# Optimization experiments

Measured on AMD Instinct MI355X. Metric: run time of the kernel, lower is better.

Reference implementation:

```python
import math
import jax
import jax.numpy as jnp
from jax import lax

D_MODEL = 2048
BATCH = 4
SEQ = 2048
DEPTH = 1
DEC_BATCH = 128
DEC_SEQ = 4
PAST_LEN = 16384

MIX_A = D_MODEL // 2
MIX_B = D_MODEL - MIX_A
GDN_HEADS = 8
GDN_DK = MIX_A // GDN_HEADS
GDN_DV = MIX_A // GDN_HEADS
QK_W = GDN_HEADS * GDN_DK
QKV_W = 2 * QK_W + GDN_HEADS * GDN_DV
CONV_W = 4
CHUNK = 64
POOL_WINDOWS = (2, 4, 8, 16)
POOL_GROUPS = len(POOL_WINDOWS)
POOL_CH = MIX_B // POOL_GROUPS
POOL_BUF = max(POOL_WINDOWS) - 1
N_MEM = 256
X_HEADS = 4
X_HEAD_DIM = D_MODEL // X_HEADS
EPS = 1e-6
COL_ZA = QKV_W
COL_A = COL_ZA + GDN_HEADS * GDN_DV
COL_B = COL_A + GDN_HEADS
COL_U = COL_B + GDN_HEADS
COL_ZB = COL_U + MIX_B
IN_COLS = COL_ZB + MIX_B


def rmsnorm(x, g):
    xf = x.astype(jnp.float32)
    y = xf * lax.rsqrt(jnp.mean(xf * xf, axis=-1, keepdims=True) + EPS) * g.astype(jnp.float32)
    return y.astype(x.dtype)


def l2norm(x):
    xf = x.astype(jnp.float32)
    return xf * lax.rsqrt(jnp.sum(xf * xf, axis=-1, keepdims=True) + EPS)


def short_conv(x, buf, w):
    t_len = x.shape[1]
    ext = jnp.concatenate([buf.astype(x.dtype), x], axis=1)
    y = sum(ext[:, j:j + t_len] * w[j] for j in range(CONV_W))
    return jax.nn.silu(y), ext[:, ext.shape[1] - (CONV_W - 1):]


def gated_delta_rule(q, k, v, g, beta, s0, chunk):
    bsz, t_len, n_h, _ = q.shape
    dv = v.shape[-1]
    n_c = t_len // chunk

    def blocks(a):
        a = a.astype(jnp.float32).reshape((bsz, n_c, chunk, n_h) + a.shape[3:])
        return jnp.moveaxis(a, (1, 3), (0, 2))

    qc, kc, vc, bc = blocks(q), blocks(k), blocks(v), blocks(beta)
    gc = jnp.cumsum(blocks(g), axis=-1)
    kb = kc * bc[..., None]
    vb = vc * bc[..., None]
    idx = jnp.arange(chunk)
    incl = idx[:, None] >= idx[None, :]
    strict = idx[:, None] > idx[None, :]
    diff = gc[..., :, None] - gc[..., None, :]
    decay_incl = jnp.exp(jnp.where(incl, diff, -jnp.inf))
    decay_strict = jnp.where(strict, decay_incl, 0.0)
    low = jnp.einsum('nbhik,nbhjk->nbhij', kb, kc) * decay_strict
    eye = jnp.eye(chunk, dtype=jnp.float32)
    t_inv = lax.linalg.triangular_solve(low + eye, jnp.broadcast_to(eye, low.shape),
                                        left_side=True, lower=True, unit_diagonal=True)
    u = jnp.einsum('nbhij,nbhjv->nbhiv', t_inv, vb)
    w = jnp.einsum('nbhij,nbhjk->nbhik', t_inv, kb * jnp.exp(gc)[..., None])
    a_intra = jnp.einsum('nbhik,nbhjk->nbhij', qc, kc) * decay_incl

    def step(s, xs):
        q_, k_, u_, w_, g_, a_ = xs
        v_new = u_ - jnp.einsum('bhck,bhkv->bhcv', w_, s)
        o = (jnp.einsum('bhck,bhkv->bhcv', q_ * jnp.exp(g_)[..., None], s)
             + jnp.einsum('bhij,bhjv->bhiv', a_, v_new))
        g_last = g_[..., -1]
        k_dec = k_ * jnp.exp(g_last[..., None] - g_)[..., None]
        s = s * jnp.exp(g_last)[..., None, None] + jnp.einsum('bhck,bhcv->bhkv', k_dec, v_new)
        return s, o

    s_fin, o = lax.scan(step, s0.astype(jnp.float32), (qc, kc, u, w, gc, a_intra))
    o = jnp.moveaxis(o, (0, 2), (1, 3)).reshape(bsz, t_len, n_h, dv)
    return o, s_fin


def multiscale_pool(u, buf, pos0, pool_w, pool_scale):
    bsz, t_len, c = u.shape
    ext = jnp.concatenate([buf.astype(u.dtype), u], axis=1)
    cs = jnp.cumsum(ext.astype(jnp.float32), axis=1)
    cs = jnp.concatenate([jnp.zeros((bsz, 1, c), jnp.float32), cs], axis=1)
    pos = pos0 + jnp.arange(t_len)
    outs = []
    for gi, win in enumerate(POOL_WINDOWS):
        sl = slice(gi * POOL_CH, (gi + 1) * POOL_CH)
        hi = cs[:, POOL_BUF + 1:POOL_BUF + 1 + t_len, sl]
        lo = cs[:, POOL_BUF + 1 - win:POOL_BUF + 1 - win + t_len, sl]
        cnt = jnp.minimum(win, pos + 1).astype(jnp.float32)[None, :, None]
        d = (hi - lo) / cnt - u[:, :, sl].astype(jnp.float32)
        outs.append(jnp.einsum('btc,cd->btd', d.astype(u.dtype), pool_w[gi]))
    y = jnp.concatenate(outs, axis=-1) * pool_scale
    return y, ext[:, ext.shape[1] - POOL_BUF:]


def memory_kv(mem, norm_mem, w_ck, w_cv):
    bsz, n_mem, _ = mem.shape
    hm = rmsnorm(mem, norm_mem)
    mk = (hm @ w_ck).reshape(bsz, n_mem, X_HEADS, X_HEAD_DIM)
    mv = (hm @ w_cv).reshape(bsz, n_mem, X_HEADS, X_HEAD_DIM)
    return mk, mv


def hybrid_layer(x, mem_k, mem_v, s0, conv_buf, pool_buf, pos0, chunk,
                 norm_mix, w_in, conv_w, a_log, dt_bias, gdn_norm, pool_w, pool_scale, w_out,
                 norm_cross, w_cq, w_co):
    bsz, t_len, _ = x.shape
    h = rmsnorm(x, norm_mix)
    proj = h @ w_in
    qkv, conv_new = short_conv(proj[..., :QKV_W], conv_buf, conv_w)
    q = l2norm(qkv[..., :QK_W].reshape(bsz, t_len, GDN_HEADS, GDN_DK)) * (GDN_DK ** -0.5)
    k = l2norm(qkv[..., QK_W:2 * QK_W].reshape(bsz, t_len, GDN_HEADS, GDN_DK))
    v = qkv[..., 2 * QK_W:].reshape(bsz, t_len, GDN_HEADS, GDN_DV)
    z_a = proj[..., COL_ZA:COL_A].reshape(bsz, t_len, GDN_HEADS, GDN_DV)
    beta = jax.nn.sigmoid(proj[..., COL_B:COL_U].astype(jnp.float32))
    g = -jnp.exp(a_log.astype(jnp.float32)) * jax.nn.softplus(
        proj[..., COL_A:COL_B].astype(jnp.float32) + dt_bias.astype(jnp.float32))
    o, s_new = gated_delta_rule(q, k, v, g, beta, s0, chunk)
    o_a = (rmsnorm(o.astype(x.dtype), gdn_norm) * jax.nn.silu(z_a)).reshape(bsz, t_len, MIX_A)
    pooled, pool_new = multiscale_pool(proj[..., COL_U:COL_ZB], pool_buf, pos0, pool_w, pool_scale)
    o_b = pooled * jax.nn.silu(proj[..., COL_ZB:])
    x = x + jnp.concatenate([o_a, o_b], axis=-1) @ w_out
    h2 = rmsnorm(x, norm_cross)
    qx = (h2 @ w_cq).reshape(bsz, t_len, X_HEADS, X_HEAD_DIM)
    scores = jnp.einsum('bthd,bmhd->bhtm', qx, mem_k).astype(jnp.float32) * (X_HEAD_DIM ** -0.5)
    probs = jax.nn.softmax(scores, axis=-1).astype(x.dtype)
    ctx = jnp.einsum('bhtm,bmhd->bthd', probs, mem_v).reshape(bsz, t_len, D_MODEL)
    x = x + ctx @ w_co
    return x, s_new, conv_new, pool_new


def setup_inputs(seed: int = 0) -> dict:
    key = jax.random.key(seed)
    ks = jax.random.split(key, 26)
    f32 = jnp.float32
    n_l = DEPTH

    def nrm(k, shape, scale):
        return jax.random.normal(k, shape, f32) * scale

    def gain(k, shape):
        return 1.0 + 0.02 * jax.random.normal(k, shape, f32)

    dt = jnp.exp(jax.random.uniform(ks[11], (n_l, GDN_HEADS), f32, math.log(1e-3), math.log(1e-1)))
    dt_bias = dt + jnp.log(-jnp.expm1(-dt))
    a_log = jnp.log(jax.random.uniform(ks[12], (n_l, GDN_HEADS), f32, 1.0, 16.0))
    return {
        "x_prompt": nrm(ks[0], (BATCH, SEQ, D_MODEL), 1.0),
        "x_sample": nrm(ks[1], (DEC_BATCH, DEC_SEQ, D_MODEL), 1.0),
        "mem_prompt": nrm(ks[2], (BATCH, N_MEM, D_MODEL), 1.0),
        "cache_mem_k": nrm(ks[3], (n_l, DEC_BATCH, N_MEM, X_HEADS, X_HEAD_DIM), 1.0),
        "cache_mem_v": nrm(ks[4], (n_l, DEC_BATCH, N_MEM, X_HEADS, X_HEAD_DIM), 1.0),
        "state_delta": nrm(ks[5], (n_l, DEC_BATCH, GDN_HEADS, GDN_DK, GDN_DV), 0.1),
        "state_conv": nrm(ks[6], (n_l, DEC_BATCH, CONV_W - 1, QKV_W), 1.0),
        "state_pool": nrm(ks[7], (n_l, DEC_BATCH, POOL_BUF, MIX_B), 1.0),
        "norm_mix": gain(ks[8], (n_l, D_MODEL)),
        "w_in": nrm(ks[9], (n_l, D_MODEL, IN_COLS), D_MODEL ** -0.5),
        "conv_w": nrm(ks[10], (n_l, CONV_W, QKV_W), CONV_W ** -0.5),
        "a_log": a_log,
        "dt_bias": dt_bias,
        "gdn_norm": gain(ks[13], (n_l, GDN_DV)),
        "pool_w": nrm(ks[14], (n_l, POOL_GROUPS, POOL_CH, POOL_CH), POOL_CH ** -0.5),
        "pool_scale": gain(ks[15], (n_l, MIX_B)),
        "w_out": nrm(ks[16], (n_l, D_MODEL, D_MODEL), D_MODEL ** -0.5),
        "norm_mem": gain(ks[17], (n_l, D_MODEL)),
        "norm_cross": gain(ks[18], (n_l, D_MODEL)),
        "w_cq": nrm(ks[19], (n_l, D_MODEL, D_MODEL), D_MODEL ** -0.5),
        "w_ck": nrm(ks[20], (n_l, D_MODEL, D_MODEL), D_MODEL ** -0.5),
        "w_cv": nrm(ks[21], (n_l, D_MODEL, D_MODEL), D_MODEL ** -0.5),
        "w_co": nrm(ks[22], (n_l, D_MODEL, D_MODEL), D_MODEL ** -0.5),
        "norm_final": gain(ks[23], (D_MODEL,)),
    }


def reference(x_prompt, x_sample, mem_prompt, cache_mem_k, cache_mem_v, state_delta, state_conv,
              state_pool, norm_mix, w_in, conv_w, a_log, dt_bias, gdn_norm, pool_w, pool_scale,
              w_out, norm_mem, norm_cross, w_cq, w_ck, w_cv, w_co, norm_final):
    xp, xs = x_prompt, x_sample
    bp, tp, _ = xp.shape
    ts = xs.shape[1]
    chunk_p = min(CHUNK, tp)
    mk_l, mv_l, dp_l, cp_l, pp_l, ds_l, cs_l, ps_l = [], [], [], [], [], [], [], []
    for l in range(DEPTH):
        lw = dict(norm_mix=norm_mix[l], w_in=w_in[l], conv_w=conv_w[l], a_log=a_log[l],
                  dt_bias=dt_bias[l], gdn_norm=gdn_norm[l], pool_w=pool_w[l],
                  pool_scale=pool_scale[l], w_out=w_out[l], norm_cross=norm_cross[l],
                  w_cq=w_cq[l], w_co=w_co[l])
        mk_p, mv_p = memory_kv(mem_prompt, norm_mem[l], w_ck[l], w_cv[l])
        xp, d_p, c_p, p_p = hybrid_layer(
            xp, mk_p, mv_p,
            jnp.zeros((bp, GDN_HEADS, GDN_DK, GDN_DV), jnp.float32),
            jnp.zeros((bp, CONV_W - 1, QKV_W), xp.dtype),
            jnp.zeros((bp, POOL_BUF, MIX_B), xp.dtype),
            0, chunk_p, **lw)
        xs, d_s, c_s, p_s = hybrid_layer(
            xs, cache_mem_k[l], cache_mem_v[l], state_delta[l], state_conv[l], state_pool[l],
            PAST_LEN, ts, **lw)
        mk_l.append(mk_p); mv_l.append(mv_p); dp_l.append(d_p); cp_l.append(c_p); pp_l.append(p_p)
        ds_l.append(d_s); cs_l.append(c_s); ps_l.append(p_s)
    y_prompt = rmsnorm(xp, norm_final)
    y_sample = rmsnorm(xs, norm_final)
    return (y_prompt, y_sample, jnp.stack(mk_l), jnp.stack(mv_l), jnp.stack(dp_l), jnp.stack(cp_l),
            jnp.stack(pp_l), jnp.stack(ds_l), jnp.stack(cs_l), jnp.stack(ps_l))
```

## Files before the change

### kernel.hip

```cpp
#include <hip/hip_runtime.h>
#include <hip/hip_cooperative_groups.h>
#include <cstdio>
#include <cstdint>

typedef unsigned short bf16_t;
typedef short bf16x8 __attribute__((ext_vector_type(8)));
typedef float f32x4 __attribute__((ext_vector_type(4)));
#define DEV __device__ __forceinline__
#define LAS __attribute__((address_space(3)))

constexpr int D = 2048, TP = 8192, TS = 512, TT = 8704, SEQ = 2048, NB = 4, SB = 128;
constexpr int NPJ = 6144;
constexpr int C_ZA = 3072, C_U = 4096, C_ZB = 5120;
constexpr int NWIN = 6272;
constexpr float EPS = 1e-6f;
constexpr int LDB = 2112, LDP = 1088, LDM = 288;

constexpr size_t O_YP = 0, O_YS = 16777216, O_MK = 17825792, O_MV = 19922944, O_DP = 22020096, O_CP = 22544384,
                 O_PP = 22581248, O_DS = 22642688, O_CS = 39419904, O_PS = 40599552;

constexpr size_t al256(size_t x) { return (x + 255) & ~(size_t)255; }
constexpr size_t WS_BAR = 0;
constexpr size_t WS_WIN = 16384;
constexpr size_t WS_WOUT = WS_WIN + (size_t)NWIN * LDB * 2;
// ... 260 lines not shown
        } else if (col < NPJ + 16) {
            *(f32x4*)(ab + (size_t)row * 16 + (col - NPJ)) = v;
        }
    }
};
struct EpiMKV {
    int m0, n0; bf16_t* mkb; bf16_t* mvt; float* out;
    DEV void operator()(int r, int c, f32x4 v) const {
        const int row = m0 + r, col = n0 + c;
        if (col < D) {
            *(f32x4*)(out + O_MK + (size_t)row * D + col) = v;
            store_bf4(mkb + (size_t)row * LDB + col, v);
        } else {
            const int cc = col - D, b = row >> 8, m = row & 255;
            *(f32x4*)(out + O_MV + (size_t)row * D + cc) = v;
            bf16_t* p = mvt + ((size_t)b * D + cc) * LDM + m;
            p[0] = f2bf(v[0]); p[LDM] = f2bf(v[1]); p[2 * LDM] = f2bf(v[2]); p[3 * LDM] = f2bf(v[3]);
        }
    }
};
struct EpiPool {
    int m0, n0; const bf16_t* proj; const float* scale; bf16_t* mix;
    DEV void operator()(int r, int c, f32x4 v) const {
        const int row = m0 + r, col = n0 + c;
        const uint2 z = *(const uint2*)(proj + (size_t)row * NPJ + C_ZB + col);
        const f32x4 s = *(const f32x4*)(scale + col);
        f32x4 o;
        o[0] = v[0] * s[0] * silu_f(bflo(z.x)); o[1] = v[1] * s[1] * silu_f(bfhi(z.x));
        o[2] = v[2] * s[2] * silu_f(bflo(z.y)); o[3] = v[3] * s[3] * silu_f(bfhi(z.y));
        store_bf4(mix + (size_t)row * LDB + 1024 + col, o);
    }
};
struct EpiResid {
    const float* res; float* dst;
    DEV void operator()(int r, int c, f32x4 v) const {
        const f32x4 x = *(const f32x4*)(res + (size_t)r * D + c);
        *(f32x4*)(dst + (size_t)r * D + c) = x + v;
    }
};
struct EpiBf {
    bf16_t* dst; int ld;
    DEV void operator()(int r, int c, f32x4 v) const { store_bf4(dst + (size_t)r * ld + c, v); }
};
struct EpiF32s {
    float* dst; int ld; float s;
    DEV void operator()(int r, int c, f32x4 v) const { *(f32x4*)(dst + (size_t)r * ld + c) = v * s; }
};

DEV int win_srccol(int n) { return n < 4096 ? n : (n < 6144 ? n + 16 : (n < 6160 ? 4096 + (n - 6144) : -1)); }
DEV void transpose_tile(const float* __restrict__ src, int ld, int srccol0, bool remap, int k0, bf16_t* __restrict__ dstrow0, int ldd, float* tile) {
    int tid = threadIdx.x & 255; asm volatile("" : "+v"(tid));
    const int tx = tid & 63, ty = tid >> 6;
    const int sc = remap ? win_srccol(srccol0 + tx) : (srccol0 + tx);
    float tv[16];
#pragma unroll
    for (int i = 0; i < 16; ++i) tv[i] = sc >= 0 ? src[(size_t)(k0 + ty + 4 * i) * ld + sc] : 0.f;
#pragma unroll
    for (int i = 0; i < 16; ++i) tile[(ty + 4 * i) * 65 + tx] = tv[i];
    __syncthreads();
    const int c2 = tid & 31, rr = tid >> 5;
#pragma unroll
    for (int i = 0; i < 8; ++i) { const int r = rr + 8 * i; *(unsigned*)(dstrow0 + (size_t)r * ldd + k0 + 2 * c2) = cvt_pk_bf16(tile[(2 * c2) * 65 + r], tile[(2 * c2 + 1) * 65 + r]); }
    __syncthreads();
}
DEV void rmsnorm_row_bf16(const float* __restrict__ x, const float* __restrict__ g, bf16_t* __restrict__ y, int lane) {
    f32x4 v[8]; float ss = 0.f;
#pragma unroll
    for (int i = 0; i < 8; ++i) { v[i] = ((const f32x4*)x)[i * 64 + lane]; ss += v[i][0] * v[i][0] + v[i][1] * v[i][1] + v[i][2] * v[i][2] + v[i][3] * v[i][3]; }
    ss = wave_sum(ss);
    const float rs = rsqrtf(ss * (1.f / 2048.f) + EPS);
#pragma unroll
    for (int i = 0; i < 8; ++i) { const f32x4 gg = ((const f32x4*)g)[i * 64 + lane]; store_bf4(y + (size_t)(i * 64 + lane) * 4, v[i] * rs * gg); }
}
DEV void rmsnorm_row_f32(const float* __restrict__ x, const float* __restrict__ g, float* __restrict__ y, int lane) {
    f32x4 v[8]; float ss = 0.f;
#pragma unroll
    for (int i = 0; i < 8; ++i) { v[i] = ((const f32x4*)x)[i * 64 + lane]; ss += v[i][0] * v[i][0] + v[i][1] * v[i][1] + v[i][2] * v[i][2] + v[i][3] * v[i][3]; }
    ss = wave_sum(ss);
    const float rs = rsqrtf(ss * (1.f / 2048.f) + EPS);
#pragma unroll
    for (int i = 0; i < 8; ++i) { const f32x4 gg = ((const f32x4*)g)[i * 64 + lane]; ((f32x4*)y)[i * 64 + lane] = v[i] * rs * gg; }
}

constexpr int QS = 136;
DEV void gdn_prep_chunk(const Params& p, int item, unsigned char* lds) {
    int tid = threadIdx.x & 255; asm volatile("" : "+v"(tid)); const int lane = tid & 63, wid = tid >> 6;
    const int c = item & 31, h = (item >> 5) & 7, b = item >> 8;
    const int row0 = b * SEQ + c * 64;
    const bf16_t* proj = (const bf16_t*)(p.ws + WS_PROJ);
    const float* ab = (const float*)(p.ws + WS_AB);
    bf16_t* qs = (bf16_t*)lds; bf16_t* ks = qs + 64 * QS; bf16_t* vs = ks + 64 * QS;
    float* lowT = (float*)lds;
    float* gcs = (float*)(lds + 3 * 64 * QS * 2);
    float* bts = gcs + 64;
    bf16_t* gW = (bf16_t*)(p.ws + WS_GW) + (size_t)item * 8192;
    bf16_t* gQ = (bf16_t*)(p.ws + WS_GQ) + (size_t)item * 8192;
    bf16_t* gKT = (bf16_t*)(p.ws + WS_GKT) + (size_t)item * 8192;
    bf16_t* gA = (bf16_t*)(p.ws + WS_GA) + (size_t)item * 4096;
    float* gU = (float*)(p.ws + WS_GU) + (size_t)item * 8192;
    float* gE = (float*)(p.ws + WS_GE) + item;

    if (wid == 3) {
        const float a = ab[(size_t)(row0 + lane) * 16 + h], bb = ab[(size_t)(row0 + lane) * 16 + 8 + h];
        const float xx = a + p.in[12][h];
        const float sp = xx > 20.f ? xx : log1pf(__expf(xx));
        float s = -__expf(p.in[11][h]) * sp;
#pragma unroll
        for (int d = 1; d < 64; d <<= 1) { const float t = __shfl_up(s, d); if (lane >= d) s += t; }
        gcs[lane] = s; bts[lane] = 1.f / (1.f + __expf(-bb));
    } else {
        const int mat = wid, rg = lane >> 4, cv = lane & 15;
        const int colg = mat * 1024 + h * 128 + cv * 8;
        const float* cw = p.in[10];
        float w[4][8];
// ... 271 lines not shown
    for (int d = 0; d < 64; ++d) __builtin_nontemporal_store(S[d], dso + (size_t)d * 128);
    __syncthreads();
    if (half == 0) {
#pragma unroll
        for (int t = 0; t < 4; ++t) { ot[t] += opart[t * 128 + c]; const float a = wave_sum(ot[t] * ot[t]); if (lane == 0) red2[wid * 4 + t] = a; }
    }
    __syncthreads();
    if (half == 0) {
        bf16_t* mix = (bf16_t*)(p.ws + WS_MIX);
        const float gn = p.in[13][c];
#pragma unroll
        for (int t = 0; t < 4; ++t) {
            const float ms = (red2[t] + red2[4 + t]) * (1.f / 128.f);
            const float z = bf2f(proj[(size_t)(r0 + t) * NPJ + C_ZA + h * 128 + c]);
            mix[(size_t)(r0 + t) * LDB + h * 128 + c] = f2bf(ot[t] * rsqrtf(ms + EPS) * gn * silu_f(z));
        }
    }
    __syncthreads();
}

DEV void attn_sample_item(const Params& p, int item, unsigned char* lds) {
    int tid = threadIdx.x & 255; asm volatile("" : "+v"(tid)); const int lane = tid & 63, wid = tid >> 6;
    const int sb = item >> 2, hd = item & 3;
    float* qs = (float*)lds;
    float* pm = qs + 2048;
    float* red = pm + 1024;
    const bf16_t* qx = (const bf16_t*)(p.ws + WS_QX);
    for (int i = tid; i < 2048; i += 256) { const int t = i >> 9, d = i & 511; qs[i] = bf2f(qx[(size_t)(TP + sb * 4 + t) * LDB + hd * 512 + d]) * 0.04419417382415922f; }
    __syncthreads();
    const float* Kc = p.in[3] + ((size_t)sb * 256) * D + hd * 512;
    const float* Vc = p.in[4] + ((size_t)sb * 256) * D + hd * 512;
    {
        const int sub = lane >> 4, l16 = lane & 15;
        for (int it = 0; it < 16; it += 2) {
            const int m = wid * 64 + it * 4 + sub;
            const float* kr = Kc + (size_t)m * D;
            f32x4 kv[8], kw[8];
#pragma unroll
            for (int i = 0; i < 8; ++i) { kv[i] = __builtin_nontemporal_load((const f32x4*)(kr + (i * 16 + l16) * 4)); kw[i] = __builtin_nontemporal_load((const f32x4*)(kr + 4 * D + (i * 16 + l16) * 4)); }
            float a0 = 0.f, a1 = 0.f, a2 = 0.f, a3 = 0.f, c0 = 0.f, c1 = 0.f, c2 = 0.f, c3 = 0.f;
#pragma unroll
            for (int i = 0; i < 8; ++i) {
                const int d = (i * 16 + l16) * 4;
                const f32x4 q0 = *(const f32x4*)(qs + d), q1 = *(const f32x4*)(qs + 512 + d), q2 = *(const f32x4*)(qs + 1024 + d), q3 = *(const f32x4*)(qs + 1536 + d);
                a0 += kv[i][0] * q0[0] + kv[i][1] * q0[1] + kv[i][2] * q0[2] + kv[i][3] * q0[3];
                a1 += kv[i][0] * q1[0] + kv[i][1] * q1[1] + kv[i][2] * q1[2] + kv[i][3] * q1[3];
                a2 += kv[i][0] * q2[0] + kv[i][1] * q2[1] + kv[i][2] * q2[2] + kv[i][3] * q2[3];
                a3 += kv[i][0] * q3[0] + kv[i][1] * q3[1] + kv[i][2] * q3[2] + kv[i][3] * q3[3];
                c0 += kw[i][0] * q0[0] + kw[i][1] * q0[1] + kw[i][2] * q0[2] + kw[i][3] * q0[3];
                c1 += kw[i][0] * q1[0] + kw[i][1] * q1[1] + kw[i][2] * q1[2] + kw[i][3] * q1[3];
                c2 += kw[i][0] * q2[0] + kw[i][1] * q2[1] + kw[i][2] * q2[2] + kw[i][3] * q2[3];
                c3 += kw[i][0] * q3[0] + kw[i][1] * q3[1] + kw[i][2] * q3[2] + kw[i][3] * q3[3];
            }
#pragma unroll
            for (int o = 1; o < 16; o <<= 1) { a0 += __shfl_xor(a0, o); a1 += __shfl_xor(a1, o); a2 += __shfl_xor(a2, o); a3 += __shfl_xor(a3, o);
                                               c0 += __shfl_xor(c0, o); c1 += __shfl_xor(c1, o); c2 += __shfl_xor(c2, o); c3 += __shfl_xor(c3, o); }
            if (l16 == 0) { *(f32x4*)(pm + m * 4) = (f32x4){a0, a1, a2, a3}; *(f32x4*)(pm + (m + 4) * 4) = (f32x4){c0, c1, c2, c3}; }
        }
    }
    __syncthreads();
    {
        const int t = wid;
        float v[4]; float mx = -3.0e38f;
#pragma unroll
        for (int i = 0; i < 4; ++i) { v[i] = pm[(i * 64 + lane) * 4 + t]; mx = fmaxf(mx, v[i]); }
        mx = wave_max(mx);
        float sm = 0.f;
#pragma unroll
        for (int i = 0; i < 4; ++i) { v[i] = __expf(v[i] - mx); sm += v[i]; }
        sm = wave_sum(sm);
        const float inv = 1.f / sm;
#pragma unroll
        for (int i = 0; i < 4; ++i) pm[(i * 64 + lane) * 4 + t] = v[i] * inv;
    }
    __syncthreads();
    {
        f32x4 acc[4][2];
#pragma unroll
        for (int t = 0; t < 4; ++t) { acc[t][0] = (f32x4){0.f, 0.f, 0.f, 0.f}; acc[t][1] = (f32x4){0.f, 0.f, 0.f, 0.f}; }
        for (int m16 = 0; m16 < 4; ++m16) {
            f32x4 va[16], vb[16];
#pragma unroll
            for (int i = 0; i < 16; ++i) { const float* vr = Vc + (size_t)(wid * 64 + m16 * 16 + i) * D; va[i] = __builtin_nontemporal_load((const f32x4*)(vr + lane * 4)); vb[i] = __builtin_nontemporal_load((const f32x4*)(vr + 256 + lane * 4)); }
#pragma unroll
            for (int i = 0; i < 16; ++i) {
                const f32x4 pr = *(const f32x4*)(pm + (wid * 64 + m16 * 16 + i) * 4);
#pragma unroll
                for (int t = 0; t < 4; ++t) { acc[t][0] += va[i] * pr[t]; acc[t][1] += vb[i] * pr[t]; }
            }
        }
#pragma unroll
        for (int t = 0; t < 4; ++t) { *(f32x4*)(red + (wid * 4 + t) * 512 + lane * 4) = acc[t][0]; *(f32x4*)(red + (wid * 4 + t) * 512 + 256 + lane * 4) = acc[t][1]; }
    }
    __syncthreads();
    {
        bf16_t* ctx = (bf16_t*)(p.ws + WS_CTX);
#pragma unroll
        for (int i = 0; i < 2; ++i) {
            const int e = (tid + 256 * i) * 4, t = e >> 9, d = e & 511;
            const f32x4 s = *(const f32x4*)(red + (0 * 4 + t) * 512 + d) + *(const f32x4*)(red + (1 * 4 + t) * 512 + d) + *(const f32x4*)(red + (2 * 4 + t) * 512 + d) + *(const f32x4*)(red + (3 * 4 + t) * 512 + d);
            store_bf4(ctx + (size_t)(TP + sb * 4 + t) * LDB + hd * 512 + d, s);
        }
    }
    __syncthreads();
}

template <int WIN>
DEV void pool_d_prompt(const bf16_t* __restrict__ proj, bf16_t* __restrict__ dpl, int row, int c8) {
    const int tloc = row & 2047;
    uint4 u[WIN];
#pragma unroll
    for (int k = 0; k < WIN; ++k) u[k] = (tloc - k >= 0) ? *(const uint4*)(proj + (size_t)(row - k) * NPJ + C_U + c8) : make_uint4(0u, 0u, 0u, 0u);
    float acc[8] = {0.f, 0.f, 0.f, 0.f, 0.f, 0.f, 0.f, 0.f};
#pragma unroll
    for (int k = 0; k < WIN; ++k) { acc[0] += bflo(u[k].x); acc[1] += bfhi(u[k].x); acc[2] += bflo(u[k].y); acc[3] += bfhi(u[k].y); acc[4] += bflo(u[k].z); acc[5] += bfhi(u[k].z); acc[6] += bflo(u[k].w); acc[7] += bfhi(u[k].w); }
    const float ic = 1.f / (float)min(WIN, tloc + 1);
    uint4 o;
    o.x = cvt_pk_bf16(acc[0] * ic - bflo(u[0].x), acc[1] * ic - bfhi(u[0].x)); o.y = cvt_pk_bf16(acc[2] * ic - bflo(u[0].y), acc[3] * ic - bfhi(u[0].y));
    o.z = cvt_pk_bf16(acc[4] * ic - bflo(u[0].z), acc[5] * ic - bfhi(u[0].z)); o.w = cvt_pk_bf16(acc[6] * ic - bflo(u[0].w), acc[7] * ic - bfhi(u[0].w));
    *(uint4*)(dpl + (size_t)row * LDP + c8) = o;
}
// ... 28 lines not shown
#ifndef REP9
#define REP9 1
#endif
#ifndef REP10
#define REP10 1
#endif
#ifndef REP11
#define REP11 1
#endif
#ifndef REP12
#define REP12 1
#endif
#ifndef NLAUNCH
#define NLAUNCH 1
#endif
#define GRID_BAR() do { if (NLAUNCH == 1) xcd_barrier(bar); } while (0)
#define IN_PH(k) (p.ph_lo <= (k) && (k) < p.ph_hi)
__global__ void __launch_bounds__(512) hymba_fwd(Params p) {
    __shared__ __attribute__((aligned(16))) unsigned char lds[131072];
    __shared__ uint4 xb_words;
    int tid = threadIdx.x; asm volatile("" : "+v"(tid)); const int lane = tid & 63, wid = tid >> 6;
    const int vb = __builtin_amdgcn_readfirstlane(tid >> 8);
    unsigned char* vlds = lds + vb * 65536;
    const int G = gridDim.x, bid = blockIdx.x, VG = 2 * G, vbid = 2 * bid + vb;
    if (tid == 0) xb_words = make_uint4(0u, 0u, 0u, 0u);
    __syncthreads();
    XcdBarrier bar; bar.bar = (unsigned*)(p.ws + WS_BAR); bar.x = 0; bar.st = (volatile LAS unsigned*)&xb_words;
    if (NLAUNCH == 1) bar = xcd_barrier_post((unsigned*)(p.ws + WS_BAR), (volatile LAS unsigned*)&xb_words);
    unsigned char* ws = p.ws;
    bf16_t* Wt_in = (bf16_t*)(ws + WS_WIN); bf16_t* Wt_out = (bf16_t*)(ws + WS_WOUT); bf16_t* Wt_cq = (bf16_t*)(ws + WS_WCQ); bf16_t* Wt_co = (bf16_t*)(ws + WS_WCO);
    bf16_t* Wt_ckv = (bf16_t*)(ws + WS_WCKV); bf16_t* Wt_pool = (bf16_t*)(ws + WS_WPOOL);
    bf16_t* hbuf = (bf16_t*)(ws + WS_H); bf16_t* hm = (bf16_t*)(ws + WS_HM); bf16_t* proj = (bf16_t*)(ws + WS_PROJ); float* ab = (float*)(ws + WS_AB);
    bf16_t* mkb = (bf16_t*)(ws + WS_MKB); bf16_t* mvt = (bf16_t*)(ws + WS_MVT); bf16_t* dpl = (bf16_t*)(ws + WS_DPL); bf16_t* mix = (bf16_t*)(ws + WS_MIX);
    float* x1 = (float*)(ws + WS_X1); bf16_t* qx = (bf16_t*)(ws + WS_QX); float* sc = (float*)(ws + WS_SC); bf16_t* pb = (bf16_t*)(ws + WS_PB);
    bf16_t* ctx = (bf16_t*)(ws + WS_CTX); float* x2 = (float*)(ws + WS_X2); float* obuf = (float*)(ws + WS_O);
#define VLOOP(t, N) for (int t##0_ = 2 * bid, t = min(t##0_ + vb, (N) - 1); t##0_ < (N); t##0_ += VG, t = min(t##0_ + vb, (N) - 1))

    if (IN_PH(0)) {
        const int NT_IN = 98 * 32, NT_SQ = 32 * 32;
        const int total = NT_IN + 5 * NT_SQ + 64;
        VLOOP(t, total) {
            if (t < NT_IN) { const int nt = t >> 5, kt = t & 31; transpose_tile(p.in[9], 6160, nt * 64, true, kt * 64, Wt_in + (size_t)nt * 64 * LDB, LDB, (float*)vlds); }
            else if (t < NT_IN + 5 * NT_SQ) {
                const int u = t - NT_IN, j = u >> 10, v = u & 1023, nt = v >> 5, kt = v & 31;
                const float* src = p.in[j == 0 ? 16 : (j == 1 ? 19 : (j == 2 ? 22 : (j == 3 ? 20 : 21)))];
                bf16_t* dst = j == 0 ? Wt_out : (j == 1 ? Wt_cq : (j == 2 ? Wt_co : (j == 3 ? Wt_ckv : Wt_ckv + (size_t)D * LDB)));
                transpose_tile(src, D, nt * 64, false, kt * 64, dst + (size_t)nt * 64 * LDB, LDB, (float*)vlds);
            } else {
                const int u = t - NT_IN - 5 * NT_SQ, g = u >> 4, v = u & 15, nt = v >> 2, kt = v & 3;
                transpose_tile(p.in[14] + (size_t)g * 65536, 256, nt * 64, false, kt * 64, Wt_pool + ((size_t)g * 256 + nt * 64) * LDM, LDM, (float*)vlds);
            }
        }
        for (int r = bid * 8 + wid; r < TT + 1024; r += G * 8) {
            if (r < TP) rmsnorm_row_bf16(p.in[0] + (size_t)r * D, p.in[8], hbuf + (size_t)r * LDB, lane);
            else if (r < TT) rmsnorm_row_bf16(p.in[1] + (size_t)(r - TP) * D, p.in[8], hbuf + (size_t)r * LDB, lane);
            else rmsnorm_row_bf16(p.in[2] + (size_t)(r - TT) * D, p.in[17], hm + (size_t)(r - TT) * LDB, lane);
        }
    }
    GRID_BAR();
    if (IN_PH(1)) {
        for (int t = bid; t < 32 * 24; t += G) { int nt, mt; tile_map(t, 32, 24, mt, nt);
            EpiProj e{mt * 256, nt * 256, proj, ab, p.out};
            gemm256_tile(hbuf + (size_t)mt * 256 * LDB, LDB, Wt_in + (size_t)nt * 256 * LDB, LDB, D, lds, e);
        }
        VLOOP(t, 4 * 48 + 256) {
            if (t < 192) { const int mt = t & 3, nt = t >> 2;
                EpiProj e{TP + mt * 128, nt * 128, proj, ab, p.out};
                gemm_tile<64>(hbuf + (size_t)(TP + mt * 128) * LDB, LDB, Wt_in + (size_t)nt * 128 * LDB, LDB, D, vlds, e);
            } else { const int u = t - 192, mt = u & 7, nt = u >> 3;
                EpiMKV e{mt * 128, nt * 128, mkb, mvt, p.out};
                gemm_tile<64>(hm + (size_t)mt * 128 * LDB, LDB, Wt_ckv + (size_t)nt * 128 * LDB, LDB, D, vlds, e);
            }
        }
        for (int rt = bid * 8 + wid; rt < TT / 16; rt += G * 8) ab_rows16(hbuf, Wt_in + (size_t)NPJ * LDB, ab, rt, lane);
    }
    GRID_BAR();
    if (IN_PH(2)) {
        VLOOP(t, 1024) gdn_prep_chunk(p, t, vlds);
        for (int i = bid * 512 + tid; i < TP * 128; i += G * 512) {
            const int row = i >> 7, c8 = (i & 127) * 8, g = c8 >> 8;
            if (g == 0) pool_d_prompt<2>(proj, dpl, row, c8); else if (g == 1) pool_d_prompt<4>(proj, dpl, row, c8);
            else if (g == 2) pool_d_prompt<8>(proj, dpl, row, c8); else pool_d_prompt<16>(proj, dpl, row, c8);
        }
// ... 35 lines not shown
            } else
            for (int t0 = 2 * bid; t0 < NSC; t0 += 2 * nsb) gdn_scan_item(p, min(t0 + vb, NSC - 1), vlds);
        } else {
            const int ob = bid - nsb, no = G - nsb;
            for (int t0 = 2 * ob; t0 < NSM; t0 += 2 * no) gdn_sample_item(p, min(t0 + vb, NSM - 1), vlds);
            for (int t0 = 2 * ob; t0 < NPL; t0 += 2 * no) { const int t = min(t0 + vb, NPL - 1); int nt, mt; tile_map(t, 68, 8, mt, nt); const int g = nt >> 1;
                EpiPool e{mt * 128, nt * 128, proj, p.in[15], mix};
                gemm_tile<64>(dpl + (size_t)mt * 128 * LDP + g * 256, LDP, Wt_pool + (size_t)nt * 128 * LDM, LDM, 256, vlds, e);
            }
        }
    }
    GRID_BAR();
    if (IN_PH(4)) {
        for (int i = bid * 512 + tid; i < TP * 8 * 16; i += G * 512) {
            const int l16 = i & 15, rh = i >> 4, h = rh & 7, row = rh >> 3;
            const float* op = obuf + (size_t)row * 1024 + h * 128 + l16 * 8;
            const f32x4 a = *(const f32x4*)op, b4 = *(const f32x4*)(op + 4);
            float ss = a[0] * a[0] + a[1] * a[1] + a[2] * a[2] + a[3] * a[3] + b4[0] * b4[0] + b4[1] * b4[1] + b4[2] * b4[2] + b4[3] * b4[3];
            ss += __shfl_xor(ss, 1); ss += __shfl_xor(ss, 2); ss += __shfl_xor(ss, 4); ss += __shfl_xor(ss, 8);
            const float rs = rsqrtf(ss * (1.f / 128.f) + EPS);
            const f32x4 g0 = *(const f32x4*)(p.in[13] + l16 * 8), g1 = *(const f32x4*)(p.in[13] + l16 * 8 + 4);
            const uint4 z = *(const uint4*)(proj + (size_t)row * NPJ + C_ZA + h * 128 + l16 * 8);
            uint4 o;
            o.x = cvt_pk_bf16(a[0] * rs * g0[0] * silu_f(bflo(z.x)), a[1] * rs * g0[1] * silu_f(bfhi(z.x)));
            o.y = cvt_pk_bf16(a[2] * rs * g0[2] * silu_f(bflo(z.y)), a[3] * rs * g0[3] * silu_f(bfhi(z.y)));
            o.z = cvt_pk_bf16(b4[0] * rs * g1[0] * silu_f(bflo(z.z)), b4[1] * rs * g1[1] * silu_f(bfhi(z.z)));
            o.w = cvt_pk_bf16(b4[2] * rs * g1[2] * silu_f(bflo(z.w)), b4[3] * rs * g1[3] * silu_f(bfhi(z.w)));
            *(uint4*)(mix + (size_t)row * LDB + h * 128 + l16 * 8) = o;
        }
    }
    GRID_BAR();
    if (IN_PH(5)) {
        for (int t = bid; t < 32 * 8; t += G) { int nt, mt; tile_map(t, 32, 8, mt, nt);
            EpiResid e{p.in[0] + (size_t)mt * 256 * D + nt * 256, x1 + (size_t)mt * 256 * D + nt * 256};
            gemm256_tile(mix + (size_t)mt * 256 * LDB, LDB, Wt_out + (size_t)nt * 256 * LDB, LDB, D, lds, e);
        }
        VLOOP(t, 8 * 32) { const int mt = t & 7, nt = t >> 3;
            EpiResid e{p.in[1] + (size_t)mt * 64 * D + nt * 64, x1 + (size_t)(TP + mt * 64) * D + nt * 64};
            gemm_tile<32>(mix + (size_t)(TP + mt * 64) * LDB, LDB, Wt_out + (size_t)nt * 64 * LDB, LDB, D, vlds, e);
        }
    }
    GRID_BAR();
    if (IN_PH(6))
    for (int r = bid * 8 + wid; r < TT; r += G * 8) rmsnorm_row_bf16(x1 + (size_t)r * D, p.in[18], hbuf + (size_t)r * LDB, lane);
    GRID_BAR();
    if (IN_PH(7)) {
        VLOOP(t, 8 * 32) { const int mt = t & 7, nt = t >> 3;
            EpiBf e{qx + (size_t)(TP + mt * 64) * LDB + nt * 64, LDB};
            gemm_tile<32>(hbuf + (size_t)(TP + mt * 64) * LDB, LDB, Wt_cq + (size_t)nt * 64 * LDB, LDB, D, vlds, e);
        }
    }
    GRID_BAR();
    if (IN_PH(7)) {
        const int ng = G >> 1;
        if (bid < ng) {
            for (int t = bid; t < 32 * 8; t += ng) { int nt, mt; tile_map(t, 32, 8, mt, nt);
                EpiBf e{qx + (size_t)mt * 256 * LDB + nt * 256, LDB};
                gemm256_tile(hbuf + (size_t)mt * 256 * LDB, LDB, Wt_cq + (size_t)nt * 256 * LDB, LDB, D, lds, e);
            }
        } else {
            const int ob = bid - ng, no = G - ng;
            for (int t0 = 2 * ob; t0 < 512; t0 += 2 * no) attn_sample_item(p, min(t0 + vb, 511), vlds);
        }
    }
    GRID_BAR();
    if (IN_PH(8)) {
        const int NS1 = 16 * 16 * 2;
        VLOOP(t, NS1) { const int bhd = t >> 5, v = t & 31, mt = v >> 1, nt = v & 1, b = bhd >> 2, hd = bhd & 3;
            EpiF32s e{sc + (size_t)(b * SEQ + mt * 128) * 1024 + hd * 256 + nt * 128, 1024, 0.04419417382415922f};
            gemm_tile<64>(qx + (size_t)(b * SEQ + mt * 128) * LDB + hd * 512, LDB, mkb + (size_t)(b * 256 + nt * 128) * LDB + hd * 512, LDB, 512, vlds, e);
        }
    }
    GRID_BAR();
    if (IN_PH(9))
    for (int r = bid * 8 + wid; r < TP * 4; r += G * 8) {
        const f32x4 v = *(const f32x4*)(sc + (size_t)r * 256 + lane * 4);
        const float mx = wave_max(fmaxf(fmaxf(v[0], v[1]), fmaxf(v[2], v[3])));
        f32x4 e; e[0] = __expf(v[0] - mx); e[1] = __expf(v[1] - mx); e[2] = __expf(v[2] - mx); e[3] = __expf(v[3] - mx);
        const float inv = 1.f / wave_sum(e[0] + e[1] + e[2] + e[3]);
        store_bf4(pb + (size_t)(r >> 2) * LDP + (r & 3) * 256 + lane * 4, e * inv);
    }
    GRID_BAR();
    if (IN_PH(10)) {
        VLOOP(t, 16 * 16 * 4) { const int bhd = t >> 6, v = t & 63, mt = v >> 2, nt = v & 3, b = bhd >> 2, hd = bhd & 3;
            EpiBf e{ctx + (size_t)(b * SEQ + mt * 128) * LDB + hd * 512 + nt * 128, LDB};
            gemm_tile<64>(pb + (size_t)(b * SEQ + mt * 128) * LDP + hd * 256, LDP, mvt + ((size_t)b * D + hd * 512 + nt * 128) * LDM, LDM, 256, vlds, e);
        }
    }
    GRID_BAR();
    if (IN_PH(11)) {
        for (int t = bid; t < 32 * 8; t += G) { int nt, mt; tile_map(t, 32, 8, mt, nt);
            EpiResid e{x1 + (size_t)mt * 256 * D + nt * 256, x2 + (size_t)mt * 256 * D + nt * 256};
            gemm256_tile(ctx + (size_t)mt * 256 * LDB, LDB, Wt_co + (size_t)nt * 256 * LDB, LDB, D, lds, e);
        }
        VLOOP(t, 8 * 32) { const int mt = t & 7, nt = t >> 3;
            EpiResid e{x1 + (size_t)(TP + mt * 64) * D + nt * 64, x2 + (size_t)(TP + mt * 64) * D + nt * 64};
            gemm_tile<32>(ctx + (size_t)(TP + mt * 64) * LDB, LDB, Wt_co + (size_t)nt * 64 * LDB, LDB, D, vlds, e);
        }
    }
    GRID_BAR();
    if (IN_PH(12))
    for (int r = bid * 8 + wid; r < TT; r += G * 8) rmsnorm_row_f32(x2 + (size_t)r * D, p.in[23], p.out + (r < TP ? O_YP + (size_t)r * D : O_YS + (size_t)(r - TP) * D), lane);
}

extern "C" void kernel_launch(void* const* d_in, const int* in_sizes, int n_in, void* d_out, int out_size, void* d_ws, size_t ws_size, hipStream_t stream) {
    static int grid = 0;
    if (grid == 0) {
        if (n_in != 24 || ws_size < WS_END) { fprintf(stderr, "kernel_launch: need 24 inputs and %zu bytes of workspace (got %d, %zu)\n", (size_t)WS_END, n_in, ws_size); grid = -1; return; }
        int dev = 0, cus = 0, per_cu = 0;
        hipGetDevice(&dev);
        hipDeviceGetAttribute(&cus, hipDeviceAttributeMultiprocessorCount, dev);
        if (hipOccupancyMaxActiveBlocksPerMultiprocessor(&per_cu, (const void*)hymba_fwd, 512, 0) != hipSuccess || per_cu < 1) { fprintf(stderr, "kernel_launch: occupancy query failed\n"); grid = -1; return; }
        if (per_cu > 1) per_cu = 1;
        grid = cus * per_cu;
        fprintf(stderr, "kernel_launch: grid %d (%d per CU)\n", grid, per_cu);
    }
    if (grid < 0) return;
    hipMemsetAsync((char*)d_ws + WS_BAR, 0, 16384, stream);
    Params p{};
    for (int i = 0; i < 24; ++i) p.in[i] = (const float*)d_in[i];
    p.out = (float*)d_out; p.ws = (unsigned char*)d_ws;
    if (NLAUNCH == 1) {
        p.ph_lo = 0; p.ph_hi = 13;
        void* args[] = {&p};
        hipError_t e = hipLaunchCooperativeKernel((const void*)hymba_fwd, dim3(grid), dim3(512), args, 0, stream);
        if (e != hipSuccess) fprintf(stderr, "kernel_launch: cooperative launch failed: %s (grid %d)\n", hipGetErrorString(e), grid);
    } else {
        for (int k = 0; k < 13; ++k) { p.ph_lo = k; p.ph_hi = k + 1; hipLaunchKernelGGL(hymba_fwd, dim3(grid), dim3(512), 0, stream, p); }
    }
}
```

Measured before the change: 1.144 ms.

## Store residual streams in bf16, enlarge transpose tiles, pipeline attention loads

The residual intermediates x1 and x2 are now stored as bf16 with stride LDB instead of fp32, and new bf16-input RMSNorm helpers read them. This halves the memory traffic for these buffers but rounds the residual stream to bf16, which may cost accuracy. The weight transpose now handles 128-row K tiles per item, so there are half as many items and each thread carries more loads in flight. The sample cross-attention K and V loops are restructured to prefetch the next rows one iteration ahead, using fewer registers. Nontemporal loads and stores are also added in several places.

```diff
diff --git a/kernel.hip b/kernel.hip
--- a/kernel.hip
+++ b/kernel.hip
@@ -316,10 +316,18 @@
     }
 };
 struct EpiResid {
-    const float* res; float* dst;
+    const float* res; bf16_t* dst;
     DEV void operator()(int r, int c, f32x4 v) const {
-        const f32x4 x = *(const f32x4*)(res + (size_t)r * D + c);
-        *(f32x4*)(dst + (size_t)r * D + c) = x + v;
+        const f32x4 x = __builtin_nontemporal_load((const f32x4*)(res + (size_t)r * D + c));
+        store_bf4(dst + (size_t)r * LDB + c, x + v);
+    }
+};
+struct EpiResidB {
+    const bf16_t* res; bf16_t* dst;
+    DEV void operator()(int r, int c, f32x4 v) const {
+        const uint2 u = *(const uint2*)(res + (size_t)r * LDB + c);
+        f32x4 x; x[0] = bflo(u.x); x[1] = bfhi(u.x); x[2] = bflo(u.y); x[3] = bfhi(u.y);
+        store_bf4(dst + (size_t)r * LDB + c, x + v);
     }
 };
 struct EpiBf {
@@ -336,15 +344,14 @@
     int tid = threadIdx.x & 255; asm volatile("" : "+v"(tid));
     const int tx = tid & 63, ty = tid >> 6;
     const int sc = remap ? win_srccol(srccol0 + tx) : (srccol0 + tx);
-    float tv[16];
-#pragma unroll
-    for (int i = 0; i < 16; ++i) tv[i] = sc >= 0 ? src[(size_t)(k0 + ty + 4 * i) * ld + sc] : 0.f;
-#pragma unroll
-    for (int i = 0; i < 16; ++i) tile[(ty + 4 * i) * 65 + tx] = tv[i];
-    __syncthreads();
-    const int c2 = tid & 31, rr = tid >> 5;
-#pragma unroll
-    for (int i = 0; i < 8; ++i) { const int r = rr + 8 * i; *(unsigned*)(dstrow0 + (size_t)r * ldd + k0 + 2 * c2) = cvt_pk_bf16(tile[(2 * c2) * 65 + r], tile[(2 * c2 + 1) * 65 + r]); }
+    float tv[32];
+#pragma unroll
+    for (int i = 0; i < 32; ++i) tv[i] = sc >= 0 ? __builtin_nontemporal_load(src + (size_t)(k0 + ty + 4 * i) * ld + sc) : 0.f;
+#pragma unroll
+    for (int i = 0; i < 32; ++i) tile[(ty + 4 * i) * 65 + tx] = tv[i];
+    __syncthreads();
+#pragma unroll
+    for (int i = 0; i < 16; ++i) { const int r = ty + 4 * i; *(unsigned*)(dstrow0 + (size_t)r * ldd + k0 + 2 * tx) = cvt_pk_bf16(tile[(2 * tx) * 65 + r], tile[(2 * tx + 1) * 65 + r]); }
     __syncthreads();
 }
 DEV void rmsnorm_row_bf16(const float* __restrict__ x, const float* __restrict__ g, bf16_t* __restrict__ y, int lane) {
@@ -356,6 +363,24 @@
 #pragma unroll
     for (int i = 0; i < 8; ++i) { const f32x4 gg = ((const f32x4*)g)[i * 64 + lane]; store_bf4(y + (size_t)(i * 64 + lane) * 4, v[i] * rs * gg); }
 }
+template <bool OUT_F32>
+DEV void rmsnorm_row_from_bf16(const bf16_t* __restrict__ x, const float* __restrict__ g, void* __restrict__ y, int lane) {
+    float v[4][8]; float ss = 0.f;
+#pragma unroll
+    for (int i = 0; i < 4; ++i) { const uint4 u = ((const uint4*)x)[i * 64 + lane];
+        v[i][0] = bflo(u.x); v[i][1] = bfhi(u.x); v[i][2] = bflo(u.y); v[i][3] = bfhi(u.y); v[i][4] = bflo(u.z); v[i][5] = bfhi(u.z); v[i][6] = bflo(u.w); v[i][7] = bfhi(u.w);
+#pragma unroll
+        for (int e = 0; e < 8; ++e) ss += v[i][e] * v[i][e]; }
+    ss = wave_sum(ss);
+    const float rs = rsqrtf(ss * (1.f / 2048.f) + EPS);
+#pragma unroll
+    for (int i = 0; i < 4; ++i) {
+        const f32x4 g0 = ((const f32x4*)g)[(i * 64 + lane) * 2], g1 = ((const f32x4*)g)[(i * 64 + lane) * 2 + 1];
+        const f32x4 o0 = (f32x4){v[i][0], v[i][1], v[i][2], v[i][3]} * rs * g0, o1 = (f32x4){v[i][4], v[i][5], v[i][6], v[i][7]} * rs * g1;
+        if (OUT_F32) { __builtin_nontemporal_store(o0, (f32x4*)y + (i * 64 + lane) * 2); __builtin_nontemporal_store(o1, (f32x4*)y + (i * 64 + lane) * 2 + 1); }
+        else { uint4 w; w.x = cvt_pk_bf16(o0[0], o0[1]); w.y = cvt_pk_bf16(o0[2], o0[3]); w.z = cvt_pk_bf16(o1[0], o1[1]); w.w = cvt_pk_bf16(o1[2], o1[3]); ((uint4*)y)[i * 64 + lane] = w; }
+    }
+}
 DEV void rmsnorm_row_f32(const float* __restrict__ x, const float* __restrict__ g, float* __restrict__ y, int lane) {
     f32x4 v[8]; float ss = 0.f;
 #pragma unroll
@@ -363,7 +388,7 @@
     ss = wave_sum(ss);
     const float rs = rsqrtf(ss * (1.f / 2048.f) + EPS);
 #pragma unroll
-    for (int i = 0; i < 8; ++i) { const f32x4 gg = ((const f32x4*)g)[i * 64 + lane]; ((f32x4*)y)[i * 64 + lane] = v[i] * rs * gg; }
+    for (int i = 0; i < 8; ++i) { const f32x4 gg = ((const f32x4*)g)[i * 64 + lane]; __builtin_nontemporal_store(v[i] * rs * gg, (f32x4*)y + i * 64 + lane); }
 }
 
 constexpr int QS = 136;
@@ -701,30 +726,35 @@
     const float* Vc = p.in[4] + ((size_t)sb * 256) * D + hd * 512;
     {
         const int sub = lane >> 4, l16 = lane & 15;
-        for (int it = 0; it < 16; it += 2) {
+        f32x4 kv[8];
+        {
+            const float* kr = Kc + (size_t)(wid * 64 + sub) * D;
+#pragma unroll
+            for (int i = 0; i < 8; ++i) kv[i] = __builtin_nontemporal_load((const f32x4*)(kr + (i * 16 + l16) * 4));
+        }
+        for (int it = 0; it < 16; ++it) {
             const int m = wid * 64 + it * 4 + sub;
-            const float* kr = Kc + (size_t)m * D;
-            f32x4 kv[8], kw[8];
-#pragma unroll
-            for (int i = 0; i < 8; ++i) { kv[i] = __builtin_nontemporal_load((const f32x4*)(kr + (i * 16 + l16) * 4)); kw[i] = __builtin_nontemporal_load((const f32x4*)(kr + 4 * D + (i * 16 + l16) * 4)); }
-            float a0 = 0.f, a1 = 0.f, a2 = 0.f, a3 = 0.f, c0 = 0.f, c1 = 0.f, c2 = 0.f, c3 = 0.f;
+            f32x4 cv[8];
+#pragma unroll
+            for (int i = 0; i < 8; ++i) cv[i] = kv[i];
+            if (it + 1 < 16) {
+                const float* kr = Kc + (size_t)(m + 4) * D;
+#pragma unroll
+                for (int i = 0; i < 8; ++i) kv[i] = __builtin_nontemporal_load((const f32x4*)(kr + (i * 16 + l16) * 4));
+            }
+            float a0 = 0.f, a1 = 0.f, a2 = 0.f, a3 = 0.f;
 #pragma unroll
             for (int i = 0; i < 8; ++i) {
                 const int d = (i * 16 + l16) * 4;
                 const f32x4 q0 = *(const f32x4*)(qs + d), q1 = *(const f32x4*)(qs + 512 + d), q2 = *(const f32x4*)(qs + 1024 + d), q3 = *(const f32x4*)(qs + 1536 + d);
-                a0 += kv[i][0] * q0[0] + kv[i][1] * q0[1] + kv[i][2] * q0[2] + kv[i][3] * q0[3];
-                a1 += kv[i][0] * q1[0] + kv[i][1] * q1[1] + kv[i][2] * q1[2] + kv[i][3] * q1[3];
-                a2 += kv[i][0] * q2[0] + kv[i][1] * q2[1] + kv[i][2] * q2[2] + kv[i][3] * q2[3];
-                a3 += kv[i][0] * q3[0] + kv[i][1] * q3[1] + kv[i][2] * q3[2] + kv[i][3] * q3[3];
-                c0 += kw[i][0] * q0[0] + kw[i][1] * q0[1] + kw[i][2] * q0[2] + kw[i][3] * q0[3];
-                c1 += kw[i][0] * q1[0] + kw[i][1] * q1[1] + kw[i][2] * q1[2] + kw[i][3] * q1[3];
-                c2 += kw[i][0] * q2[0] + kw[i][1] * q2[1] + kw[i][2] * q2[2] + kw[i][3] * q2[3];
-                c3 += kw[i][0] * q3[0] + kw[i][1] * q3[1] + kw[i][2] * q3[2] + kw[i][3] * q3[3];
-            }
-#pragma unroll
-            for (int o = 1; o < 16; o <<= 1) { a0 += __shfl_xor(a0, o); a1 += __shfl_xor(a1, o); a2 += __shfl_xor(a2, o); a3 += __shfl_xor(a3, o);
-                                               c0 += __shfl_xor(c0, o); c1 += __shfl_xor(c1, o); c2 += __shfl_xor(c2, o); c3 += __shfl_xor(c3, o); }
-            if (l16 == 0) { *(f32x4*)(pm + m * 4) = (f32x4){a0, a1, a2, a3}; *(f32x4*)(pm + (m + 4) * 4) = (f32x4){c0, c1, c2, c3}; }
+                a0 += cv[i][0] * q0[0] + cv[i][1] * q0[1] + cv[i][2] * q0[2] + cv[i][3] * q0[3];
+                a1 += cv[i][0] * q1[0] + cv[i][1] * q1[1] + cv[i][2] * q1[2] + cv[i][3] * q1[3];
+                a2 += cv[i][0] * q2[0] + cv[i][1] * q2[1] + cv[i][2] * q2[2] + cv[i][3] * q2[3];
+                a3 += cv[i][0] * q3[0] + cv[i][1] * q3[1] + cv[i][2] * q3[2] + cv[i][3] * q3[3];
+            }
+#pragma unroll
+            for (int o = 1; o < 16; o <<= 1) { a0 += __shfl_xor(a0, o); a1 += __shfl_xor(a1, o); a2 += __shfl_xor(a2, o); a3 += __shfl_xor(a3, o); }
+            if (l16 == 0) *(f32x4*)(pm + m * 4) = (f32x4){a0, a1, a2, a3};
         }
     }
     __syncthreads();
@@ -747,15 +777,22 @@
         f32x4 acc[4][2];
 #pragma unroll
         for (int t = 0; t < 4; ++t) { acc[t][0] = (f32x4){0.f, 0.f, 0.f, 0.f}; acc[t][1] = (f32x4){0.f, 0.f, 0.f, 0.f}; }
-        for (int m16 = 0; m16 < 4; ++m16) {
-            f32x4 va[16], vb[16];
-#pragma unroll
-            for (int i = 0; i < 16; ++i) { const float* vr = Vc + (size_t)(wid * 64 + m16 * 16 + i) * D; va[i] = __builtin_nontemporal_load((const f32x4*)(vr + lane * 4)); vb[i] = __builtin_nontemporal_load((const f32x4*)(vr + 256 + lane * 4)); }
-#pragma unroll
-            for (int i = 0; i < 16; ++i) {
-                const f32x4 pr = *(const f32x4*)(pm + (wid * 64 + m16 * 16 + i) * 4);
-#pragma unroll
-                for (int t = 0; t < 4; ++t) { acc[t][0] += va[i] * pr[t]; acc[t][1] += vb[i] * pr[t]; }
+        f32x4 va[4], vb[4];
+#pragma unroll
+        for (int i = 0; i < 4; ++i) { const float* vr = Vc + (size_t)(wid * 64 + i) * D; va[i] = __builtin_nontemporal_load((const f32x4*)(vr + lane * 4)); vb[i] = __builtin_nontemporal_load((const f32x4*)(vr + 256 + lane * 4)); }
+        for (int m4 = 0; m4 < 16; ++m4) {
+            f32x4 ca[4], cb[4];
+#pragma unroll
+            for (int i = 0; i < 4; ++i) { ca[i] = va[i]; cb[i] = vb[i]; }
+            if (m4 + 1 < 16) {
+#pragma unroll
+                for (int i = 0; i < 4; ++i) { const float* vr = Vc + (size_t)(wid * 64 + (m4 + 1) * 4 + i) * D; va[i] = __builtin_nontemporal_load((const f32x4*)(vr + lane * 4)); vb[i] = __builtin_nontemporal_load((const f32x4*)(vr + 256 + lane * 4)); }
+            }
+#pragma unroll
+            for (int i = 0; i < 4; ++i) {
+                const f32x4 pr = *(const f32x4*)(pm + (wid * 64 + m4 * 4 + i) * 4);
+#pragma unroll
+                for (int t = 0; t < 4; ++t) { acc[t][0] += ca[i] * pr[t]; acc[t][1] += cb[i] * pr[t]; }
             }
         }
 #pragma unroll
@@ -850,23 +887,23 @@
     bf16_t* Wt_ckv = (bf16_t*)(ws + WS_WCKV); bf16_t* Wt_pool = (bf16_t*)(ws + WS_WPOOL);
     bf16_t* hbuf = (bf16_t*)(ws + WS_H); bf16_t* hm = (bf16_t*)(ws + WS_HM); bf16_t* proj = (bf16_t*)(ws + WS_PROJ); float* ab = (float*)(ws + WS_AB);
     bf16_t* mkb = (bf16_t*)(ws + WS_MKB); bf16_t* mvt = (bf16_t*)(ws + WS_MVT); bf16_t* dpl = (bf16_t*)(ws + WS_DPL); bf16_t* mix = (bf16_t*)(ws + WS_MIX);
-    float* x1 = (float*)(ws + WS_X1); bf16_t* qx = (bf16_t*)(ws + WS_QX); float* sc = (float*)(ws + WS_SC); bf16_t* pb = (bf16_t*)(ws + WS_PB);
-    bf16_t* ctx = (bf16_t*)(ws + WS_CTX); float* x2 = (float*)(ws + WS_X2); float* obuf = (float*)(ws + WS_O);
+    bf16_t* x1 = (bf16_t*)(ws + WS_X1); bf16_t* qx = (bf16_t*)(ws + WS_QX); float* sc = (float*)(ws + WS_SC); bf16_t* pb = (bf16_t*)(ws + WS_PB);
+    bf16_t* ctx = (bf16_t*)(ws + WS_CTX); bf16_t* x2 = (bf16_t*)(ws + WS_X2); float* obuf = (float*)(ws + WS_O);
 #define VLOOP(t, N) for (int t##0_ = 2 * bid, t = min(t##0_ + vb, (N) - 1); t##0_ < (N); t##0_ += VG, t = min(t##0_ + vb, (N) - 1))
 
     if (IN_PH(0)) {
-        const int NT_IN = 98 * 32, NT_SQ = 32 * 32;
-        const int total = NT_IN + 5 * NT_SQ + 64;
+        const int NT_IN = 98 * 16, NT_SQ = 32 * 16;
+        const int total = NT_IN + 5 * NT_SQ + 32;
         VLOOP(t, total) {
-            if (t < NT_IN) { const int nt = t >> 5, kt = t & 31; transpose_tile(p.in[9], 6160, nt * 64, true, kt * 64, Wt_in + (size_t)nt * 64 * LDB, LDB, (float*)vlds); }
+            if (t < NT_IN) { const int nt = t >> 4, kt = t & 15; transpose_tile(p.in[9], 6160, nt * 64, true, kt * 128, Wt_in + (size_t)nt * 64 * LDB, LDB, (float*)vlds); }
             else if (t < NT_IN + 5 * NT_SQ) {
-                const int u = t - NT_IN, j = u >> 10, v = u & 1023, nt = v >> 5, kt = v & 31;
+                const int u = t - NT_IN, j = u >> 9, v = u & 511, nt = v >> 4, kt = v & 15;
                 const float* src = p.in[j == 0 ? 16 : (j == 1 ? 19 : (j == 2 ? 22 : (j == 3 ? 20 : 21)))];
                 bf16_t* dst = j == 0 ? Wt_out : (j == 1 ? Wt_cq : (j == 2 ? Wt_co : (j == 3 ? Wt_ckv : Wt_ckv + (size_t)D * LDB)));
-                transpose_tile(src, D, nt * 64, false, kt * 64, dst + (size_t)nt * 64 * LDB, LDB, (float*)vlds);
+                transpose_tile(src, D, nt * 64, false, kt * 128, dst + (size_t)nt * 64 * LDB, LDB, (float*)vlds);
             } else {
-                const int u = t - NT_IN - 5 * NT_SQ, g = u >> 4, v = u & 15, nt = v >> 2, kt = v & 3;
-                transpose_tile(p.in[14] + (size_t)g * 65536, 256, nt * 64, false, kt * 64, Wt_pool + ((size_t)g * 256 + nt * 64) * LDM, LDM, (float*)vlds);
+                const int u = t - NT_IN - 5 * NT_SQ, g = u >> 3, v = u & 7, nt = v >> 1, kt = v & 1;
+                transpose_tile(p.in[14] + (size_t)g * 65536, 256, nt * 64, false, kt * 128, Wt_pool + ((size_t)g * 256 + nt * 64) * LDM, LDM, (float*)vlds);
             }
         }
         for (int r = bid * 8 + wid; r < TT + 1024; r += G * 8) {
@@ -968,17 +1005,17 @@
     GRID_BAR();
     if (IN_PH(5)) {
         for (int t = bid; t < 32 * 8; t += G) { int nt, mt; tile_map(t, 32, 8, mt, nt);
-            EpiResid e{p.in[0] + (size_t)mt * 256 * D + nt * 256, x1 + (size_t)mt * 256 * D + nt * 256};
+            EpiResid e{p.in[0] + (size_t)mt * 256 * D + nt * 256, x1 + (size_t)mt * 256 * LDB + nt * 256};
             gemm256_tile(mix + (size_t)mt * 256 * LDB, LDB, Wt_out + (size_t)nt * 256 * LDB, LDB, D, lds, e);
         }
         VLOOP(t, 8 * 32) { const int mt = t & 7, nt = t >> 3;
-            EpiResid e{p.in[1] + (size_t)mt * 64 * D + nt * 64, x1 + (size_t)(TP + mt * 64) * D + nt * 64};
+            EpiResid e{p.in[1] + (size_t)mt * 64 * D + nt * 64, x1 + (size_t)(TP + mt * 64) * LDB + nt * 64};
             gemm_tile<32>(mix + (size_t)(TP + mt * 64) * LDB, LDB, Wt_out + (size_t)nt * 64 * LDB, LDB, D, vlds, e);
         }
     }
     GRID_BAR();
     if (IN_PH(6))
-    for (int r = bid * 8 + wid; r < TT; r += G * 8) rmsnorm_row_bf16(x1 + (size_t)r * D, p.in[18], hbuf + (size_t)r * LDB, lane);
+    for (int r = bid * 8 + wid; r < TT; r += G * 8) rmsnorm_row_from_bf16<false>(x1 + (size_t)r * LDB, p.in[18], hbuf + (size_t)r * LDB, lane);
     GRID_BAR();
     if (IN_PH(7)) {
         VLOOP(t, 8 * 32) { const int mt = t & 7, nt = t >> 3;
@@ -1026,17 +1063,17 @@
     GRID_BAR();
     if (IN_PH(11)) {
         for (int t = bid; t < 32 * 8; t += G) { int nt, mt; tile_map(t, 32, 8, mt, nt);
-            EpiResid e{x1 + (size_t)mt * 256 * D + nt * 256, x2 + (size_t)mt * 256 * D + nt * 256};
+            EpiResidB e{x1 + (size_t)mt * 256 * LDB + nt * 256, x2 + (size_t)mt * 256 * LDB + nt * 256};
             gemm256_tile(ctx + (size_t)mt * 256 * LDB, LDB, Wt_co + (size_t)nt * 256 * LDB, LDB, D, lds, e);
         }
         VLOOP(t, 8 * 32) { const int mt = t & 7, nt = t >> 3;
-            EpiResid e{x1 + (size_t)(TP + mt * 64) * D + nt * 64, x2 + (size_t)(TP + mt * 64) * D + nt * 64};
+            EpiResidB e{x1 + (size_t)(TP + mt * 64) * LDB + nt * 64, x2 + (size_t)(TP + mt * 64) * LDB + nt * 64};
             gemm_tile<32>(ctx + (size_t)(TP + mt * 64) * LDB, LDB, Wt_co + (size_t)nt * 64 * LDB, LDB, D, vlds, e);
         }
     }
     GRID_BAR();
     if (IN_PH(12))
-    for (int r = bid * 8 + wid; r < TT; r += G * 8) rmsnorm_row_f32(x2 + (size_t)r * D, p.in[23], p.out + (r < TP ? O_YP + (size_t)r * D : O_YS + (size_t)(r - TP) * D), lane);
+    for (int r = bid * 8 + wid; r < TT; r += G * 8) rmsnorm_row_from_bf16<true>(x2 + (size_t)r * LDB, p.in[23], p.out + (r < TP ? O_YP + (size_t)r * D : O_YS + (size_t)(r - TP) * D), lane);
 }
 
 extern "C" void kernel_launch(void* const* d_in, const int* in_sizes, int n_in, void* d_out, int out_size, void* d_ws, size_t ws_size, hipStream_t stream) {
```

After: 1.100 ms. 3.9% less time.
